# Performance work log

Measured on AMD Instinct MI355X. Metric: run time of the kernel, lower is better.

Reference implementation:

```python
"""Hybrid YOCO-style decoder trunk: gated linear attention (GLA) self-decoder layers followed by
forgetting-attention (FoX) cross-decoder layers that all read one shared K/V (plus shared forget-gate
cumulative sums) computed from the residual stream after the last GLA layer.
Each layer: macaron half-step SwiGLU -> token mixer -> half-step SwiGLU + gated per-layer input embedding,
every sub-layer wrapped in DeepNorm post-LayerNorm: x <- LN(alpha * x + sublayer(x)).

Inputs:  x (BATCH, SEQ, D_MODEL) float32, p (DEPTH, BATCH, SEQ, PLE_DIM) float32, plus weights.
Output:  (BATCH, SEQ, D_MODEL).
"""
import jax, jax.numpy as jnp
from jax import lax

D_MODEL = 1024
BATCH = 2
SEQ = 16384
DEPTH = 4

N_A = DEPTH // 2
N_B = DEPTH - N_A

GLA_HEADS = 4
GLA_KD = D_MODEL // 2
GLA_VD = D_MODEL
GLA_DK = GLA_KD // GLA_HEADS
GLA_DV = GLA_VD // GLA_HEADS
GLA_RANK = 16
GLA_TAU = 16.0
GLA_CHUNK = 64

FOX_HEADS = 16
FOX_HEAD_DIM = 64
FOX_WIDTH = FOX_HEADS * FOX_HEAD_DIM
FOX_BLOCK = 128

D_FF = 2816
PLE_DIM = 256
LN_EPS = 1e-5
DEEPNORM_ALPHA = (2 * DEPTH) ** 0.25
DEEPNORM_BETA = (8 * DEPTH) ** -0.25


def layer_norm(x, g, b):
    xf = x.astype(jnp.float32)
    mu = jnp.mean(xf, axis=-1, keepdims=True)
    var = jnp.mean(jnp.square(xf - mu), axis=-1, keepdims=True)
    return ((xf - mu) * lax.rsqrt(var + LN_EPS) * g + b).astype(x.dtype)


def swiglu(x, w_in, w_out):
    g, u = jnp.split(x @ w_in, 2, axis=-1)
    return (jax.nn.silu(g) * u) @ w_out


def _to_chunks(t, hd):
    b, s, _ = t.shape
    return t.reshape(b, s // GLA_CHUNK, GLA_CHUNK, GLA_HEADS, hd).transpose(0, 3, 1, 2, 4)


def gla_mixer(x, w_in, w_a2, b_a, gn_g, gn_b, w_o):
    """Chunked gated linear attention: S_t = diag(a_t) S_{t-1} + k_t^T v_t, o_t = q_t S_t."""
    bsz, s, _ = x.shape
    proj = x @ w_in
    q, k, v, r, a_lr = jnp.split(
        proj, [GLA_KD, 2 * GLA_KD, 2 * GLA_KD + GLA_VD, 2 * GLA_KD + 2 * GLA_VD], axis=-1)
    log_a = jax.nn.log_sigmoid((a_lr @ w_a2).astype(jnp.float32) + b_a) / GLA_TAU

    q = _to_chunks(q * (GLA_DK ** -0.5), GLA_DK)
    k = _to_chunks(k, GLA_DK)
    v = _to_chunks(v, GLA_DV)
    bcum = jnp.cumsum(_to_chunks(log_a, GLA_DK), axis=3)
    b_last = bcum[..., -1:, :]

    q_dec = q * jnp.exp(bcum)
    k_intra = k * jnp.exp(-bcum)
    k_state = k * jnp.exp(b_last - bcum)

    causal = jnp.tril(jnp.ones((GLA_CHUNK, GLA_CHUNK), dtype=bool))
    attn = jnp.einsum('bhncd,bhnsd->bhncs', q_dec, k_intra)
    attn = jnp.where(causal, attn, 0.0)
    o_intra = jnp.einsum('bhncs,bhnsv->bhncv', attn, v.astype(attn.dtype))

    def step(state, inp):
        q_c, k_c, v_c, dec_c = inp
        o_c = jnp.einsum('bhcd,bhdv->bhcv', q_c, state)
        state = state * dec_c[..., None] + jnp.einsum('bhcd,bhcv->bhdv', k_c, v_c.astype(state.dtype))
        return state, o_c

    state0 = jnp.zeros((bsz, GLA_HEADS, GLA_DK, GLA_DV), dtype=q_dec.dtype)
    xs = (jnp.moveaxis(q_dec, 2, 0), jnp.moveaxis(k_state, 2, 0),
          jnp.moveaxis(v, 2, 0), jnp.moveaxis(jnp.exp(b_last[..., 0, :]), 2, 0))
    _, o_inter = lax.scan(step, state0, xs)
    o = o_intra + jnp.moveaxis(o_inter, 0, 2)

    o = o.transpose(0, 2, 3, 1, 4).reshape(bsz, s, GLA_HEADS, GLA_DV)
    o = layer_norm(o, gn_g.reshape(GLA_HEADS, GLA_DV), gn_b.reshape(GLA_HEADS, GLA_DV))
    o = o.reshape(bsz, s, GLA_VD).astype(x.dtype) * jax.nn.silu(r)
    return o @ w_o


def fox_shared_kv(h, w_kvf, b_f):
    """Shared K, V and cumulative log forget gates for all FoX layers, from stream h."""
    bsz, s, _ = h.shape
    kvf = h @ w_kvf
    k, v, f_logit = jnp.split(kvf, [FOX_WIDTH, 2 * FOX_WIDTH], axis=-1)
    log_f = jax.nn.log_sigmoid(f_logit.astype(jnp.float32) + b_f)
    c = jnp.cumsum(log_f, axis=1).transpose(0, 2, 1)
    k = k.reshape(bsz, s, FOX_HEADS, FOX_HEAD_DIM).transpose(0, 2, 1, 3)
    v = v.reshape(bsz, s, FOX_HEADS, FOX_HEAD_DIM).transpose(0, 2, 1, 3)
    return k, v, c


def fox_mixer(x, k, v, c, w_in, w_o):
    """Forgetting attention: logit[t,s] = q_t.k_s/sqrt(d) + c_t - c_s (s <= t), softmax, output gate."""
    bsz, s, _ = x.shape
    q, g = jnp.split(x @ w_in, 2, axis=-1)
    q = (q * (FOX_HEAD_DIM ** -0.5)).reshape(bsz, s, FOX_HEADS, FOX_HEAD_DIM).transpose(0, 2, 1, 3)
    nb = s // FOX_BLOCK
    q_blocks = q.reshape(bsz, FOX_HEADS, nb, FOX_BLOCK, FOX_HEAD_DIM).transpose(2, 0, 1, 3, 4)
    c_blocks = c.reshape(bsz, FOX_HEADS, nb, FOX_BLOCK).transpose(2, 0, 1, 3)
    k_pos = jnp.arange(s)

    def one_block(args):
        qb, cb, start = args
        logits = jnp.einsum('bhqd,bhkd->bhqk', qb, k).astype(jnp.float32)
        logits = logits + cb[..., :, None] - c[:, :, None, :]
        q_pos = start + jnp.arange(FOX_BLOCK)
        logits = jnp.where(k_pos[None, :] <= q_pos[:, None], logits, -jnp.inf)
        probs = jax.nn.softmax(logits, axis=-1)
        return jnp.einsum('bhqk,bhkd->bhqd', probs.astype(v.dtype), v)

    o = lax.map(one_block, (q_blocks, c_blocks, jnp.arange(nb) * FOX_BLOCK))
    o = o.transpose(1, 0, 3, 2, 4).reshape(bsz, s, FOX_WIDTH)
    o = o * jax.nn.sigmoid(g)
    return o @ w_o


def setup_inputs(seed: int = 0) -> dict:
    key = jax.random.key(seed)
    ks = jax.random.split(key, 32)
    f32 = jnp.float32

    def nrm(k, shape, fan_in, scale=1.0):
        return jax.random.normal(k, shape, f32) * (scale * fan_in ** -0.5)

    def gain(k, shape):
        return 1.0 + 0.02 * jax.random.normal(k, shape, f32)

    def bias(k, shape):
        return 0.02 * jax.random.normal(k, shape, f32)

    gla_in_width = 2 * GLA_KD + 2 * GLA_VD + GLA_RANK
    return {
        "x": jax.random.normal(ks[0], (BATCH, SEQ, D_MODEL), f32),
        "p": jax.random.normal(ks[1], (DEPTH, BATCH, SEQ, PLE_DIM), f32),
        "ffn1_w_in": nrm(ks[2], (DEPTH, D_MODEL, 2 * D_FF), D_MODEL),
        "ffn1_w_out": nrm(ks[3], (DEPTH, D_FF, D_MODEL), D_FF, DEEPNORM_BETA),
        "ln1_g": gain(ks[4], (DEPTH, D_MODEL)),
        "ln1_b": bias(ks[5], (DEPTH, D_MODEL)),
        "gla_w_in": nrm(ks[6], (N_A, D_MODEL, gla_in_width), D_MODEL),
        "gla_w_a2": nrm(ks[7], (N_A, GLA_RANK, GLA_KD), GLA_RANK),
        "gla_b_a": bias(ks[8], (N_A, GLA_KD)),
        "gla_gn_g": gain(ks[9], (N_A, GLA_VD)),
        "gla_gn_b": bias(ks[10], (N_A, GLA_VD)),
        "gla_w_o": nrm(ks[11], (N_A, GLA_VD, D_MODEL), GLA_VD, DEEPNORM_BETA),
        "fox_w_kvf": nrm(ks[12], (D_MODEL, 2 * FOX_WIDTH + FOX_HEADS), D_MODEL),
        "fox_b_f": 2.0 + 2.0 * jax.random.uniform(ks[13], (FOX_HEADS,), f32),
        "fox_w_in": nrm(ks[14], (N_B, D_MODEL, 2 * FOX_WIDTH), D_MODEL),
        "fox_w_o": nrm(ks[15], (N_B, FOX_WIDTH, D_MODEL), FOX_WIDTH, DEEPNORM_BETA),
        "ln2_g": gain(ks[16], (DEPTH, D_MODEL)),
        "ln2_b": bias(ks[17], (DEPTH, D_MODEL)),
        "ffn2_w_in": nrm(ks[18], (DEPTH, D_MODEL, 2 * D_FF), D_MODEL),
        "ffn2_w_out": nrm(ks[19], (DEPTH, D_FF, D_MODEL), D_FF, DEEPNORM_BETA),
        "ple_w_gate": nrm(ks[20], (DEPTH, D_MODEL, D_MODEL), D_MODEL),
        "ple_w_proj": nrm(ks[21], (DEPTH, PLE_DIM, D_MODEL), PLE_DIM, DEEPNORM_BETA),
        "ln3_g": gain(ks[22], (DEPTH, D_MODEL)),
        "ln3_b": bias(ks[23], (DEPTH, D_MODEL)),
    }


def reference(x, p, ffn1_w_in, ffn1_w_out, ln1_g, ln1_b, gla_w_in, gla_w_a2, gla_b_a, gla_gn_g,
              gla_gn_b, gla_w_o, fox_w_kvf, fox_b_f, fox_w_in, fox_w_o, ln2_g, ln2_b,
              ffn2_w_in, ffn2_w_out, ple_w_gate, ple_w_proj, ln3_g, ln3_b):
    k_sh = v_sh = c_sh = None
    for i in range(DEPTH):
        if i == N_A:
            k_sh, v_sh, c_sh = fox_shared_kv(x, fox_w_kvf, fox_b_f)
        x = layer_norm(DEEPNORM_ALPHA * x + 0.5 * swiglu(x, ffn1_w_in[i], ffn1_w_out[i]),
                       ln1_g[i], ln1_b[i])
        if i < N_A:
            mix = gla_mixer(x, gla_w_in[i], gla_w_a2[i], gla_b_a[i], gla_gn_g[i], gla_gn_b[i], gla_w_o[i])
        else:
            j = i - N_A
            mix = fox_mixer(x, k_sh, v_sh, c_sh, fox_w_in[j], fox_w_o[j])
        x = layer_norm(DEEPNORM_ALPHA * x + mix, ln2_g[i], ln2_b[i])
        ple = jax.nn.sigmoid(x @ ple_w_gate[i]) * (p[i] @ ple_w_proj[i])
        x = layer_norm(DEEPNORM_ALPHA * x + 0.5 * swiglu(x, ffn2_w_in[i], ffn2_w_out[i]) + ple,
                       ln3_g[i], ln3_b[i])
    return x
```

## Files before the change

### kernel.hip

```cpp
#include <hip/hip_runtime.h>
#include <hip/hip_cooperative_groups.h>
#include <cstdio>
#include <cstdint>
namespace cg = cooperative_groups;
namespace pg8 {
#define PG8_LAS __attribute__((address_space(3)))
typedef unsigned short bf16_t;
typedef short bf16x8 __attribute__((ext_vector_type(8)));
typedef float f32x4 __attribute__((ext_vector_type(4)));
typedef unsigned u32x4 __attribute__((ext_vector_type(4)));
constexpr int BM = 256, BK = 64, HALF = 128, HTB = HALF * BK * 2  , STAGE_BYTES = 8 * HTB, NXCD = 8, WGM = 8;

__host__ __device__ __forceinline__ int lds_byte(int r, int c) { const int st = (r >> 4) * 2 + (c >> 5), rr = r & 15, cc = c & 31, ob = rr * 64 + cc * 2; return st * 1024 + (ob ^ (((ob >> 9) & 1) << 5)); }
__host__ __device__ __forceinline__ void stage_rc(int b, int& R, int& C) { const int st = b / 1024, sb = b % 1024, swz = sb ^ (((sb >> 9) & 1) << 5); R = (st >> 1) * 16 + swz / 64; C = (st & 1) * 32 + (swz % 64) / 2; }
__host__ __device__ __forceinline__ int perm32(int rho) { const int n = rho >> 4, i = rho & 15; return 8 * (i >> 2) + 4 * n + (i & 3); }

struct Unit { int pm, pn; };
struct Gemm { const bf16_t* A; const bf16_t* Bt; int M, N, K; };

struct StaticOrder {
    int nM, nN, nwg, G, c;
    __host__ __device__ void init(int M, int N, int G_, int c_) { nM = M / BM; nN = N / BM; nwg = nM * nN; G = G_; c = c_; }
    __host__ __device__ bool next(int i, Unit& u) const {
        const long L = (long)i * G + c; if (L >= nwg) return false;
// ... 420 lines not shown
  #define GAPB(MF,X,B) do{ MF; X[B]=EX(X[B]); X[B+1]=EX(X[B+1]); X[B+2]=EX(X[B+2]); X[B+3]=EX(X[B+3]); PIN(X); SBAR(); }while(0)
  #define VRD(i) do{ vlo[i]=vtr(vp_+(((i)>>2)*4096+((i)&3)*1024)); vhi[i]=vtr(vp_+(((i)>>2)*4096+((i)&3)*1024+512)); }while(0)
  #define KRD(G,j) do{ if(G){ kload2(kf,kp0+sl_next,j); SBAR(); } }while(0)
  #define STEP(C0,C1,P0,P1,t,GK,GV,GL) do{ SBAR(); \
    const lds_cptr vp_=vp0+sl_prev; \
    _Pragma("unroll") for(int r=0;r<16;++r){C0[r]-=mhat;C1[r]-=mhat;} \
    VRD(0); SBAR(); float sacc=(P0[0]+P0[1]); \
    GAPA(C0=__builtin_amdgcn_mfma_f32_32x32x16_bf16(kf[0],qr[0],C0,0,0,0), P0[2],P0[3],P0[4],P0[5],     pw0[0]=PKW(P0,0), pw0[1]=PKW(P0,2), pw0); \
    VRD(4); SBAR(); GAPA(C1=__builtin_amdgcn_mfma_f32_32x32x16_bf16(kf[1],qr[0],C1,0,0,0), P0[6],P0[7],P0[8],P0[9],     pw0[2]=PKW(P0,4), pw0[3]=PKW(P0,6), pw0); \
    VRD(1); SBAR(); GAPA(C0=__builtin_amdgcn_mfma_f32_32x32x16_bf16(kf[2],qr[1],C0,0,0,0),   P0[10],P0[11],P0[12],P0[13], pw1[0]=PKW(P0,8), pw1[1]=PKW(P0,10), pw1); \
    VRD(5); SBAR(); GAPA(C1=__builtin_amdgcn_mfma_f32_32x32x16_bf16(kf[3],qr[1],C1,0,0,0),   P0[14],P0[15],P1[0],P1[1],   pw1[2]=PKW(P0,12),pw1[3]=PKW(P0,14), pw1); \
    VRD(2); SBAR(); GAPA(C0=__builtin_amdgcn_mfma_f32_32x32x16_bf16(kf[4],qr[2],C0,0,0,0),   P1[2],P1[3],P1[4],P1[5],     pw2[0]=PKW(P1,0), pw2[1]=PKW(P1,2), pw2); \
    VRD(6); SBAR(); GAPA(C1=__builtin_amdgcn_mfma_f32_32x32x16_bf16(kf[5],qr[2],C1,0,0,0),   P1[6],P1[7],P1[8],P1[9],     pw2[2]=PKW(P1,4), pw2[3]=PKW(P1,6), pw2); \
    VRD(3); SBAR(); GAPA(C0=__builtin_amdgcn_mfma_f32_32x32x16_bf16(kf[6],qr[3],C0,0,0,0),   P1[10],P1[11],P1[12],P1[13], pw3[0]=PKW(P1,8), pw3[1]=PKW(P1,10), pw3); \
    VRD(7); SBAR(); GAPA(C1=__builtin_amdgcn_mfma_f32_32x32x16_bf16(kf[7],qr[3],C1,0,0,0),   P1[14],P1[15],0.f,0.f,       pw3[2]=PKW(P1,12),pw3[3]=PKW(P1,14), pw3); \
    l_reg+=sacc; \
    if(GV){LDB(P0,P1,(t)+1);} \
    if(GK){DMA_K((t)+3,sl_cur);} if(GV){DMA_V((t)+1,sl_next);} \
    CMASK(C0,C1,t); \
    { float a=MX3(C0[0],C0[1],C1[0]),b=MX3(C0[2],C0[3],C1[1]); a=MX3(a,C1[2],C1[3]); \
      _Pragma("unroll") for(int r=4;r<16;r+=4){a=MX3(a,C0[r],C0[r+1]);b=MX3(b,C0[r+2],C0[r+3]);a=MX3(a,C1[r],C1[r+1]);b=MX3(b,C1[r+2],C1[r+3]);} \
      float rm=__builtin_fmaxf(a,b); { auto rr=__builtin_amdgcn_permlane32_swap(__float_as_uint(rm),__float_as_uint(rm),false,false); rm=__builtin_fmaxf(__uint_as_float(rr[0]),__uint_as_float(rr[1])); } \
      resc=false; \
      if(__builtin_expect(__any(rm>(float)THRL),0)){ const float dl=__builtin_fmaxf(rm,0.f); mhat+=dl; \
        _Pragma("unroll") for(int r=0;r<16;++r){C0[r]-=dl;C1[r]-=dl;} \
        const float f=__builtin_amdgcn_exp2f(-dl); l_reg*=f; if(hi==0)wsf[r32]=f; resc=true; } } \
    SBAR(); \
    GAPB(o[0]=__builtin_amdgcn_mfma_f32_32x32x16_bf16(PAF(0),VFR(0),o[0],0,0,0), C0,0); \
    GAPB(o[1]=__builtin_amdgcn_mfma_f32_32x32x16_bf16(PAF(0),VFR(4),o[1],0,0,0), C0,4); \
    KRD(GL,0); GAPB(o[0]=__builtin_amdgcn_mfma_f32_32x32x16_bf16(PAF(1),VFR(1),o[0],0,0,0), C0,8); \
    KRD(GL,1); GAPB(o[1]=__builtin_amdgcn_mfma_f32_32x32x16_bf16(PAF(1),VFR(5),o[1],0,0,0), C0,12); \
    KRD(GL,2); GAPB(o[0]=__builtin_amdgcn_mfma_f32_32x32x16_bf16(PAF(2),VFR(2),o[0],0,0,0), C1,0); \
    KRD(GL,3); GAPB(o[1]=__builtin_amdgcn_mfma_f32_32x32x16_bf16(PAF(2),VFR(6),o[1],0,0,0), C1,4); \
    GAPB(o[0]=__builtin_amdgcn_mfma_f32_32x32x16_bf16(PAF(3),VFR(3),o[0],0,0,0), C1,8); \
    GAPB(o[1]=__builtin_amdgcn_mfma_f32_32x32x16_bf16(PAF(3),VFR(7),o[1],0,0,0), C1,12); \
    }while(0)
  int t=1;
  #undef CMASK
  #define CMASK(P0,P1,t) do{}while(0)
  for(;t+5<NT;t+=2){
    STEP(pB0,pB1,pA0,pA1,t,true,true,true);     WAIT_BAR(2); RESC(); ROT();
    STEP(pA0,pA1,pB0,pB1,t+1,true,true,true);   WAIT_BAR(2); RESC(); ROT();
  }
  #undef CMASK
  #define CMASK(P0,P1,t) do{int jb_=(t)-(NT-4); if(jb_>=0)cmask(P0,P1,jb_,qrel,hi);}while(0)
  #define ENDW(tt) do{ if((tt)+3<NT){WAIT_BAR(2);} else if((tt)+2<NT){WAIT_BAR(1);} else {WAIT_BAR(0);} }while(0)
  for(;t+1<NT;t+=2){
    STEP(pB0,pB1,pA0,pA1,t,(t+3<NT),(t+1<NT),(t+1<NT));       ENDW(t);   RESC(); ROT();
    STEP(pA0,pA1,pB0,pB1,t+1,(t+4<NT),(t+2<NT),(t+2<NT));     ENDW(t+1); RESC(); ROT();
  }
  STEP(pB0,pB1,pA0,pA1,NT-1,false,false,false); RESC();
  { float sacc=pB0[0]+pB0[1]; _Pragma("unroll") for(int r=2;r<16;++r)sacc+=pB0[r]; _Pragma("unroll") for(int r=0;r<16;++r)sacc+=pB1[r]; l_reg+=sacc;
    pw0=(u32x4){PKW(pB0,0),PKW(pB0,2),PKW(pB0,4),PKW(pB0,6)};pw1=(u32x4){PKW(pB0,8),PKW(pB0,10),PKW(pB0,12),PKW(pB0,14)};pw2=(u32x4){PKW(pB1,0),PKW(pB1,2),PKW(pB1,4),PKW(pB1,6)};pw3=(u32x4){PKW(pB1,8),PKW(pB1,10),PKW(pB1,12),PKW(pB1,14)};
    SBAR(); pv(o,vb0+sl_cur,PAF(0),PAF(1),PAF(2),PAF(3)); }
  #undef PKW
  #undef PAF
  #undef VFR
  #undef PIN
  #undef MX3
  #undef GAPA
  #undef GAPB
  #undef EX
  #undef VRD
  #undef KRD
  #undef STEP
  #undef ENDW
  {auto rr=__builtin_amdgcn_permlane32_swap(__float_as_uint(l_reg),__float_as_uint(l_reg),false,false);l_reg=__uint_as_float(rr[0])+__uint_as_float(rr[1]);}
  if(hi==0)wsf[32+r32]=l_reg;asm volatile("s_waitcnt lgkmcnt(0)":::"memory");
  float rli[16];
  #pragma unroll
  for(int r=0;r<16;++r)rli[r]=__builtin_amdgcn_rcpf(wsf[32+crow(r,hi)]);
  bf16*Ow=O+(rowbase+q0+wid*QBLK)*DM+h*D;
  { bf16*stg=(bf16*)(shm+LDS_OST)+wid*2048;
    #pragma unroll
    for(int r=0;r<16;++r){const int orow=crow(r,hi);
      #pragma unroll
      for(int d0=0;d0<2;++d0)stg[orow*64+d0*32+r32]=__float2bfloat16(o[d0][r]*rli[r]);}
    asm volatile("s_waitcnt lgkmcnt(0)":::"memory");
    const bf16*Gw=Gt+(rowbase+q0+wid*QBLK)*DM+h*D;
    #pragma unroll
    for(int i=0;i<4;++i){const int row=i*8+(lane>>3),ch=lane&7; u32x4 v=*(const u32x4*)(stg+row*64+ch*8); const u32x4 gq=*(const u32x4*)(Gw+(long)row*DM+ch*8);
      #pragma unroll
      for(int e=0;e<4;++e){ const float o0=__uint_as_float(v[e]<<16),o1=__uint_as_float(v[e]&0xffff0000u),g0=__uint_as_float(gq[e]<<16),g1=__uint_as_float(gq[e]&0xffff0000u);
        const float s0=__builtin_amdgcn_rcpf(1.f+__builtin_amdgcn_exp2f(-1.4426950408889634f*g0)),s1=__builtin_amdgcn_rcpf(1.f+__builtin_amdgcn_exp2f(-1.4426950408889634f*g1));
        v[e]=cvtpk_s(o0*s0,o1*s1); }
      ATTN_STORE16(Ow+(long)row*DM+ch*8,v);} }
  asm volatile("s_waitcnt lgkmcnt(0)\n\ts_barrier":::"memory");
  #undef DMA_K
  #undef DMA_V
  #undef LDB
  #undef CMASK
  #undef START
  #undef RESC
  #undef ROT
}
constexpr int ATTN_LDS_BYTES=LDS_BYTES;
struct AttnTensors { const bf16* Q; const bf16* K; const bf16* V; bf16* O; const bf16* G; const float* C; float kmax; };
struct AttnUnit { int bh; int qb; };
struct StaticOrder {
  int vcu,G;
  __device__ __forceinline__ explicit StaticOrder(int grid,int block):vcu((grid%8==0)?(block%8)*(grid/8)+block/8:block),G(grid){}
  __device__ __forceinline__ bool next(int i,AttnUnit&u)const{
    if(G==256){ if(i>=8)return false; const int s=vcu&7; u.bh=vcu>>3; const int qi=i*8+((i&1)?7-s:s); u.qb=NQB-1-qi; return true; }
    const int L=i*G+vcu; if(L>=BATCH*NHEAD*NQB)return false; u.bh=L%(BATCH*NHEAD); u.qb=NQB-1-L/(BATCH*NHEAD); return true; }
  __device__ __forceinline__ void a_ready(const AttnUnit&)const{}
  __device__ __forceinline__ void done(const AttnUnit&)const{}
};
template<class Sched,int THRL=8> __device__ __forceinline__ void attn_phase(char*lds,const AttnTensors&T,const Sched&S){
  AttnUnit u;
  for(int i=0;S.next(i,u);++i){ S.a_ready(u); attn_unit<THRL>(u.bh/NHEAD,u.bh%NHEAD,u.qb,T.Q,T.K,T.V,T.O,T.G,T.C+(long)u.bh*SEQ,T.kmax,lds); S.done(u); }
}
#undef SBAR
#undef WAIT_BAR
}
#ifndef PG8_SP2
#define PG8_SP2 true
#endif
#ifndef PG8_ALIGN
#define PG8_ALIGN true
#endif
constexpr int NWAVES = 8;
constexpr int SEQL = 16384, NB = 2, M = NB * SEQL, D = 1024, FF = 2816, PLE = 256, DEPTH = 4;
constexpr int GLA_IN = 3088, GLA_INP = 3328, KVF_N = 2064, KVF_NP = 2304;
constexpr int NCH = SEQL / 64;
constexpr float LN_EPS = 1e-5f;
constexpr float DN_ALPHA = 1.681792830507429f;
constexpr size_t MiB = 1u << 20;
constexpr size_t WS_W = 1 * MiB, WS_XB = 50 * MiB, WS_AR = 114 * MiB, WS_END = (114 + 476) * MiB;
constexpr size_t OW_F1IN = 0, OW_F1OUT = 5767168, OW_F2IN = 8650752, OW_F2OUT = 14417920, OW_PG = 17301504, OW_PP = 18350080, OW_MIXIN = 18612224, OW_MIXO = 22020096, OW_KVF = 23068672;
constexpr size_t AR_H = 0, AR_PB = 176 * MiB, AR_PLE = 280 * MiB, AR_KSH = 344 * MiB, AR_VSH = 408 * MiB, AR_CSH = 472 * MiB, AR_FLOG = 474 * MiB;
constexpr size_t AR_GQ = 0, AR_GK = 32 * MiB, AR_GV = 64 * MiB, AR_GR = 128 * MiB, AR_GA = 192 * MiB, AR_GD = 194 * MiB, AR_GKT = 196 * MiB, AR_GVT = 228 * MiB, AR_GST = 292 * MiB;
constexpr size_t AR_FQ = 0, AR_FG = 64 * MiB;
constexpr int LDS_BYTES = 150016;
static_assert(attn_body::ATTN_LDS_BYTES <= LDS_BYTES && pg8::STAGE_BYTES <= LDS_BYTES, "LDS map");

#define LAS __attribute__((address_space(3)))
typedef unsigned short bf16;
typedef unsigned v4u __attribute__((ext_vector_type(4)));
typedef unsigned v2u __attribute__((ext_vector_type(2)));
typedef float f32x4 __attribute__((ext_vector_type(4)));
typedef float f32x16 __attribute__((ext_vector_type(16)));
typedef short bf16x8 __attribute__((ext_vector_type(8)));
typedef short bf16x4 __attribute__((ext_vector_type(4)));
#define LDS_WAIT() asm volatile("s_waitcnt lgkmcnt(0)" ::: "memory")
__device__ __forceinline__ unsigned pk2(float lo, float hi) { typedef float f2 __attribute__((ext_vector_type(2))); typedef __bf16 b2 __attribute__((ext_vector_type(2))); f2 v = {lo, hi}; b2 b = __builtin_convertvector(v, b2); return __builtin_bit_cast(unsigned, b); }
__device__ __forceinline__ float bflo(unsigned w) { return __uint_as_float(w << 16); }
__device__ __forceinline__ float bfhi(unsigned w) { return __uint_as_float(w & 0xffff0000u); }
template <int O> __device__ __forceinline__ float swz_xor(float v) { return __int_as_float(__builtin_amdgcn_ds_swizzle(__float_as_int(v), (O << 10) | 0x1f)); }
__device__ __forceinline__ float half_sum(float v) { auto rr = __builtin_amdgcn_permlane32_swap(__float_as_uint(v), __float_as_uint(v), false, false); return __uint_as_float(rr[0]) + __uint_as_float(rr[1]); }
__device__ __forceinline__ float half_max(float v) { auto rr = __builtin_amdgcn_permlane32_swap(__float_as_uint(v), __float_as_uint(v), false, false); return fmaxf(__uint_as_float(rr[0]), __uint_as_float(rr[1])); }
__device__ __forceinline__ float wave_sum(float v) { v += swz_xor<1>(v); v += swz_xor<2>(v); v += swz_xor<4>(v); v += swz_xor<8>(v); v += swz_xor<16>(v); return half_sum(v); }
__device__ __forceinline__ float wave_max(float v) { v = fmaxf(v, swz_xor<1>(v)); v = fmaxf(v, swz_xor<2>(v)); v = fmaxf(v, swz_xor<4>(v)); v = fmaxf(v, swz_xor<8>(v)); v = fmaxf(v, swz_xor<16>(v)); return half_max(v); }

struct Args { const float* in[24]; float* out; unsigned char* ws; };

struct Frame {
    unsigned char* lds; unsigned char* ws; unsigned char* ar;
    int tid, lane, wave, G, gw, NGW, bx;
};

__device__ __forceinline__ void tr_item(const float* __restrict__ W, int K, int N, int nblk, bf16* __restrict__ WT, int mode, float* scr, int item, int lane) {
    const int kb = item / nblk, nb = item % nblk, k0 = 64 * kb, n0 = 32 * nb;
    const int nn = n0 + (lane & 31); const bool ok = nn < N;
#pragma unroll 8
    for (int i = 0; i < 32; ++i) { const int kk = 2 * i + (lane >> 5); scr[kk * 33 + (lane & 31)] = ok ? W[(size_t)(k0 + kk) * N + nn] : 0.f; }
    LDS_WAIT();
    const int c = lane & 7;
#pragma unroll
    for (int j = 0; j < 4; ++j) { const int n = (lane >> 3) + 8 * j; const float* s = scr + (8 * c) * 33 + n;
        v4u o; o.x = pk2(s[0 * 33], s[1 * 33]); o.y = pk2(s[2 * 33], s[3 * 33]); o.z = pk2(s[4 * 33], s[5 * 33]); o.w = pk2(s[6 * 33], s[7 * 33]);
        const int gn = n0 + n; int drow = gn;
        if (mode) drow = (gn < FF) ? (gn / 128) * 256 + (gn % 128) : ((gn - FF) / 128) * 256 + 128 + ((gn - FF) % 128);
        *(v4u*)(WT + (size_t)drow * K + k0 + 8 * c) = o; }
    LDS_WAIT();
}
__device__ __forceinline__ void convert_weights(const Frame& F, const float* w_f1in, const float* w_f2in, const float* w_f1out, const float* w_f2out, const float* w_pg, const float* w_pp, const float* w_glain, const float* w_foxin, const float* w_glao, const float* w_foxo, const float* w_kvf, int L, bool with_kvf) {
    float* scr = (float*)(F.lds + F.wave * 16384);
    bf16* Wb = (bf16*)(F.ws + WS_W);
    const int I0 = 16 * 176, I1 = 44 * 32, I4 = 16 * 32, I5 = 4 * 32, I6 = (L < 2) ? 16 * (GLA_INP / 32) : 16 * 64, I7 = 16 * 32, I8 = with_kvf ? 16 * (KVF_NP / 32) : 0;
    const int NIT = 2 * I0 + 2 * I1 + I4 + I5 + I6 + I7 + I8;
    for (int it = F.gw; it < NIT; it += F.NGW) {
        int r = it;
        if (r < I0) { tr_item(w_f1in + (size_t)L * D * 2 * FF, D, 2 * FF, 176, Wb + OW_F1IN, 1, scr, r, F.lane); continue; } r -= I0;
        if (r < I0) { tr_item(w_f2in + (size_t)L * D * 2 * FF, D, 2 * FF, 176, Wb + OW_F2IN, 1, scr, r, F.lane); continue; } r -= I0;
        if (r < I1) { tr_item(w_f1out + (size_t)L * FF * D, FF, D, 32, Wb + OW_F1OUT, 0, scr, r, F.lane); continue; } r -= I1;
        if (r < I1) { tr_item(w_f2out + (size_t)L * FF * D, FF, D, 32, Wb + OW_F2OUT, 0, scr, r, F.lane); continue; } r -= I1;
        if (r < I4) { tr_item(w_pg + (size_t)L * D * D, D, D, 32, Wb + OW_PG, 0, scr, r, F.lane); continue; } r -= I4;
        if (r < I5) { tr_item(w_pp + (size_t)L * PLE * D, PLE, D, 32, Wb + OW_PP, 0, scr, r, F.lane); continue; } r -= I5;
        if (r < I6) { if (L < 2) tr_item(w_glain + (size_t)L * D * GLA_IN, D, GLA_IN, GLA_INP / 32, Wb + OW_MIXIN, 0, scr, r, F.lane);
                      else tr_item(w_foxin + (size_t)(L - 2) * D * 2048, D, 2048, 64, Wb + OW_MIXIN, 0, scr, r, F.lane); continue; } r -= I6;
        if (r < I7) { tr_item((L < 2) ? w_glao + (size_t)L * D * D : w_foxo + (size_t)(L - 2) * D * D, D, D, 32, Wb + OW_MIXO, 0, scr, r, F.lane); continue; } r -= I7;
        tr_item(w_kvf, D, KVF_N, KVF_NP / 32, Wb + OW_KVF, 0, scr, r, F.lane);
    }
}
__device__ __forceinline__ void cvt_rows(const Frame& F, const float* __restrict__ src, bf16* __restrict__ dst, size_t n) {
    const size_t nthr = (size_t)F.G * 512, t0 = (size_t)F.bx * 512 + F.tid;
    for (size_t i = t0 * 8; i < n; i += nthr * 8) {
        const f32x4 a = *(const f32x4*)(src + i), b = *(const f32x4*)(src + i + 4);
        v4u o; o.x = pk2(a[0], a[1]); o.y = pk2(a[2], a[3]); o.z = pk2(b[0], b[1]); o.w = pk2(b[2], b[3]);
        *(v4u*)(dst + i) = o;
    }
}
__device__ __forceinline__ void ln_phase(const Frame& F, const float* __restrict__ g, const float* __restrict__ bta, float* X, bf16* XB) {
    f32x4 gv[4], bv[4];
#pragma unroll
    for (int j = 0; j < 4; ++j) { gv[j] = ((const f32x4*)g)[F.lane + 64 * j]; bv[j] = ((const f32x4*)bta)[F.lane + 64 * j]; }
    for (int m = F.gw; m < M; m += F.NGW) {
        f32x4* xr = (f32x4*)(X + (size_t)m * D) + F.lane;
        f32x4 v[4]; float s = 0.f;
#pragma unroll
        for (int j = 0; j < 4; ++j) { v[j] = xr[64 * j]; s += (v[j][0] + v[j][1]) + (v[j][2] + v[j][3]); }
        const float mean = wave_sum(s) * (1.f / D); float s2 = 0.f;
#pragma unroll
        for (int j = 0; j < 4; ++j) { v[j] = v[j] - mean; s2 += (v[j][0] * v[j][0] + v[j][1] * v[j][1]) + (v[j][2] * v[j][2] + v[j][3] * v[j][3]); }
        const float rstd = 1.f / sqrtf(wave_sum(s2) * (1.f / D) + LN_EPS);
        v2u* o8 = (v2u*)(XB + (size_t)m * D) + F.lane;
#pragma unroll
        for (int j = 0; j < 4; ++j) { const f32x4 y = v[j] * rstd * gv[j] + bv[j]; xr[64 * j] = y; v2u w; w.x = pk2(y[0], y[1]); w.y = pk2(y[2], y[3]); o8[64 * j] = w; }
    }
}
__device__ __forceinline__ void cumsum_phase(const Frame& F, const float* __restrict__ flog, float* __restrict__ cs) {
    float* sh = (float*)F.lds;
    for (int u = F.bx; u < NB * 16; u += F.G) {
        const int b = u >> 4, h = u & 15; const float* src = flog + ((size_t)b * SEQL + (size_t)F.tid * 32) * 16 + h;
        float tot = 0.f;
#pragma unroll 8
        for (int i = 0; i < 32; ++i) tot += src[i * 16];
        __syncthreads();
        sh[F.tid] = tot;
        __syncthreads();
        float pre = 0.f;
        for (int i = 0; i < F.tid; ++i) pre += sh[i];
        float* dst = cs + (size_t)u * SEQL + F.tid * 32;
#pragma unroll 8
        for (int i = 0; i < 32; ++i) { pre += src[i * 16]; dst[i] = pre; }
    }
}
__device__ __forceinline__ void kmax_phase(const Frame& F, const bf16* __restrict__ KS, unsigned* cell) {
    float mx = 0.f;
    for (int m = F.gw; m < M; m += F.NGW) {
        const v4u a = *(const v4u*)(KS + (size_t)m * D + F.lane * 16), b = *(const v4u*)(KS + (size_t)m * D + F.lane * 16 + 8);
        float ss = 0.f;
#pragma unroll
        for (int e = 0; e < 4; ++e) { const float x0 = bflo(a[e]), x1 = bfhi(a[e]), y0 = bflo(b[e]), y1 = bfhi(b[e]); ss += x0 * x0 + x1 * x1 + y0 * y0 + y1 * y1; }
        ss += swz_xor<1>(ss); ss += swz_xor<2>(ss);
        mx = fmaxf(mx, ss);
    }
    mx = wave_max(mx);
    if (F.lane == 0) atomicMax(cell, __float_as_uint(mx));
}
__device__ __forceinline__ unsigned f2bf1(float x) { return pk2(x, 0.f) & 0xffffu; }
#define MFMA32(a, b, c) __builtin_amdgcn_mfma_f32_32x32x16_bf16((a), (b), (c), 0, 0, 0)
#define MFMA16(a, b, c) __builtin_amdgcn_mfma_f32_16x16x32_bf16((a), (b), (c), 0, 0, 0)
__device__ __forceinline__ void gla_prep(const Frame& F, const float* __restrict__ wa2, const float* __restrict__ ba) {
    bf16* GQ = (bf16*)(F.ar + AR_GQ); bf16* GK = (bf16*)(F.ar + AR_GK); const bf16* GV = (const bf16*)(F.ar + AR_GV); const float* GA = (const float*)(F.ar + AR_GA);
    float* GD = (float*)(F.ar + AR_GD); bf16* GKT = (bf16*)(F.ar + AR_GKT); bf16* GVT = (bf16*)(F.ar + AR_GVT);
    float* sa = (float*)F.lds; bf16* sv = (bf16*)(F.lds + 4096);
    const int j = F.tid;
    float w[16];
#pragma unroll
    for (int m = 0; m < 16; ++m) w[m] = wa2[m * 512 + j];
    const float bj = ba[j];
    for (int cu = F.bx; cu < NB * NCH; cu += F.G) {
        const size_t m0 = (size_t)cu * 64;
        __syncthreads();
        if (F.tid < 256) ((f32x4*)sa)[F.tid] = ((const f32x4*)(GA + m0 * 16))[F.tid];
        __syncthreads();
        float cum = 0.f; unsigned kt[32];
#pragma unroll
        for (int r = 0; r < 64; ++r) {
            const f32x4 a0 = ((const f32x4*)sa)[r * 4], a1 = ((const f32x4*)sa)[r * 4 + 1], a2 = ((const f32x4*)sa)[r * 4 + 2], a3 = ((const f32x4*)sa)[r * 4 + 3];
            float z = bj;
            z += a0[0] * w[0] + a0[1] * w[1] + a0[2] * w[2] + a0[3] * w[3];
            z += a1[0] * w[4] + a1[1] * w[5] + a1[2] * w[6] + a1[3] * w[7];
            z += a2[0] * w[8] + a2[1] * w[9] + a2[2] * w[10] + a2[3] * w[11];
            z += a3[0] * w[12] + a3[1] * w[13] + a3[2] * w[14] + a3[3] * w[15];
            cum += pg8::flogsig(z) * 0.0625f;
            const float e = __expf(cum), ei = __expf(-cum);
            const size_t o = (m0 + r) * 512 + j;
            GQ[o] = (bf16)f2bf1(bflo((unsigned)GQ[o]) * e);
            const unsigned kb = f2bf1(bflo((unsigned)GK[o]) * ei);
            GK[o] = (bf16)kb;
            if (r & 1) kt[r >> 1] |= kb << 16; else kt[r >> 1] = kb;
        }
        GD[(size_t)cu * 512 + j] = __expf(cum);
        v4u* kd = (v4u*)(GKT + ((size_t)cu * 512 + j) * 64);
#pragma unroll
        for (int i = 0; i < 8; ++i) { v4u t; t.x = kt[4 * i]; t.y = kt[4 * i + 1]; t.z = kt[4 * i + 2]; t.w = kt[4 * i + 3]; kd[i] = t; }
        for (int h = 0; h < 4; ++h) {
            __syncthreads();
#pragma unroll
            for (int i = 0; i < 4; ++i) { const int q = F.tid + 512 * i, row = q >> 5, cc = q & 31;
                *(v4u*)(sv + row * 264 + cc * 8) = *(const v4u*)(GV + (m0 + row) * 1024 + h * 256 + cc * 8); }
            __syncthreads();
            const int c = F.tid & 255, half = F.tid >> 8;
            unsigned vt[16];
#pragma unroll
            for (int s = 0; s < 16; ++s) vt[s] = (unsigned)sv[(half * 32 + 2 * s) * 264 + c] | ((unsigned)sv[(half * 32 + 2 * s + 1) * 264 + c] << 16);
            v4u* vd = (v4u*)(GVT + ((size_t)cu * 1024 + h * 256 + c) * 64 + half * 32);
#pragma unroll
            for (int i = 0; i < 4; ++i) { v4u t; t.x = vt[4 * i]; t.y = vt[4 * i + 1]; t.z = vt[4 * i + 2]; t.w = vt[4 * i + 3]; vd[i] = t; }
        }
    }
}
__device__ __forceinline__ void gla_scan(const Frame& F) {
    const bf16* GKT = (const bf16*)(F.ar + AR_GKT); const bf16* GVT = (const bf16*)(F.ar + AR_GVT); const float* GD = (const float*)(F.ar + AR_GD); bf16* GST = (bf16*)(F.ar + AR_GST);
    if (F.wave < 4) {
        const int l15 = F.lane & 15, l4 = F.lane >> 4;
        for (int wt = F.bx * 4 + F.wave; wt < 1024; wt += F.G * 4) {
            const int bh = wt >> 7, ib = (wt >> 4) & 7, cb = wt & 15, b = bh >> 2, h = bh & 3;
            const bf16* kp = GKT + ((size_t)b * NCH * 512 + h * 128 + ib * 16 + l15) * 64 + 8 * l4;
            const bf16* vp = GVT + ((size_t)b * NCH * 1024 + h * 256 + cb * 16 + l15) * 64 + 8 * l4;
            const float* dp = GD + (size_t)b * NCH * 512 + h * 128 + ib * 16 + 4 * l4;
            bf16* sp = GST + ((size_t)bh * NCH * 256 + cb * 16 + l15) * 128 + ib * 16 + 4 * l4;
            f32x4 S = {0.f, 0.f, 0.f, 0.f};
            bf16x8 ka[8][2], vb[8][2]; f32x4 dd[8];
#define SC_LOAD(u, n) do { ka[u][0] = *(const bf16x8*)(kp + (size_t)(n) * 32768); ka[u][1] = *(const bf16x8*)(kp + (size_t)(n) * 32768 + 32); \
                           vb[u][0] = *(const bf16x8*)(vp + (size_t)(n) * 65536); vb[u][1] = *(const bf16x8*)(vp + (size_t)(n) * 65536 + 32); \
                           dd[u] = *(const f32x4*)(dp + (size_t)(n) * 512); } while (0)
#pragma unroll
            for (int u = 0; u < 8; ++u) SC_LOAD(u, u);
            for (int n0 = 0; n0 < NCH; n0 += 8) {
#pragma unroll
                for (int u = 0; u < 8; ++u) {
                    const int n = n0 + u;
                    v2u st; st.x = pk2(S[0], S[1]); st.y = pk2(S[2], S[3]);
                    *(v2u*)(sp + (size_t)n * 32768) = st;
                    S = MFMA16(ka[u][0], vb[u][0], S); S = MFMA16(ka[u][1], vb[u][1], S);
                    S = S * dd[u];
                    if (n + 8 < NCH) SC_LOAD(u, n + 8);
                }
            }
#undef SC_LOAD
        }
    }
}
__device__ __forceinline__ void gla_out(const Frame& F, const float* __restrict__ gng, const float* __restrict__ gnb) {
    const bf16* GQ = (const bf16*)(F.ar + AR_GQ); const bf16* GK = (const bf16*)(F.ar + AR_GK); const bf16* GVT = (const bf16*)(F.ar + AR_GVT);
    const bf16* GST = (const bf16*)(F.ar + AR_GST); const bf16* GR = (const bf16*)(F.ar + AR_GR); bf16* OG = (bf16*)(F.ar + AR_GV);
    float* red = (float*)F.lds;
    const int lane = F.lane, r32 = lane & 31, hi = lane >> 5, w = F.wave;
    int par = 0;
    for (int uid = F.bx; uid < NB * NCH * 4; uid += F.G, par ^= 1) {
        const int cu = uid >> 2, h = uid & 3; const size_t m0 = (size_t)cu * 64;
        const int bh = (cu / NCH) * 4 + h, n = cu % NCH;
        f32x16 X00 = {}, X01 = {}, X11 = {};
        const bf16* qb = GQ + (m0 + r32) * 512 + h * 128 + 8 * hi;
        const bf16* kb = GK + (m0 + r32) * 512 + h * 128 + 8 * hi;
#pragma unroll
        for (int ks = 0; ks < 8; ++ks) {
            const bf16x8 q0 = *(const bf16x8*)(qb + ks * 16), q1 = *(const bf16x8*)(qb + 32 * 512 + ks * 16);
            const bf16x8 k0 = *(const bf16x8*)(kb + ks * 16), k1 = *(const bf16x8*)(kb + 32 * 512 + ks * 16);
            X00 = MFMA32(k0, q0, X00); X01 = MFMA32(k0, q1, X01); X11 = MFMA32(k1, q1, X11);
        }
#pragma unroll
        for (int reg = 0; reg < 16; ++reg) { const int sp = (reg & 3) + 8 * (reg >> 2) + 4 * hi; if (sp > r32) { X00[reg] = 0.f; X11[reg] = 0.f; } }
        bf16x8 B00[2], B01[2], B11[2];
#pragma unroll
        for (int sk = 0; sk < 2; ++sk) {
            v4u t;
            t.x = pk2(X00[8 * sk], X00[8 * sk + 1]); t.y = pk2(X00[8 * sk + 2], X00[8 * sk + 3]); t.z = pk2(X00[8 * sk + 4], X00[8 * sk + 5]); t.w = pk2(X00[8 * sk + 6], X00[8 * sk + 7]); B00[sk] = __builtin_bit_cast(bf16x8, t);
            t.x = pk2(X01[8 * sk], X01[8 * sk + 1]); t.y = pk2(X01[8 * sk + 2], X01[8 * sk + 3]); t.z = pk2(X01[8 * sk + 4], X01[8 * sk + 5]); t.w = pk2(X01[8 * sk + 6], X01[8 * sk + 7]); B01[sk] = __builtin_bit_cast(bf16x8, t);
            t.x = pk2(X11[8 * sk], X11[8 * sk + 1]); t.y = pk2(X11[8 * sk + 2], X11[8 * sk + 3]); t.z = pk2(X11[8 * sk + 4], X11[8 * sk + 5]); t.w = pk2(X11[8 * sk + 6], X11[8 * sk + 7]); B11[sk] = __builtin_bit_cast(bf16x8, t);
        }
        f32x16 o0 = {}, o1 = {};
        const bf16* vtp = GVT + ((size_t)cu * 1024 + h * 256 + 32 * w + r32) * 64 + 4 * hi;
#pragma unroll
        for (int stp = 0; stp < 2; ++stp)
#pragma unroll
            for (int sk = 0; sk < 2; ++sk) {
                const v2u lo = *(const v2u*)(vtp + 32 * stp + 16 * sk), hh = *(const v2u*)(vtp + 32 * stp + 16 * sk + 8);
                v4u t; t.x = lo.x; t.y = lo.y; t.z = hh.x; t.w = hh.y; const bf16x8 Av = __builtin_bit_cast(bf16x8, t);
                if (stp == 0) { o0 = MFMA32(Av, B00[sk], o0); o1 = MFMA32(Av, B01[sk], o1); } else { o1 = MFMA32(Av, B11[sk], o1); }
            }
        const bf16* stq = GST + (((size_t)bh * NCH + n) * 256 + 32 * w + r32) * 128 + 8 * hi;
#pragma unroll
        for (int ks = 0; ks < 8; ++ks) {
            const bf16x8 As = *(const bf16x8*)(stq + ks * 16);
            const bf16x8 q0 = *(const bf16x8*)(qb + ks * 16), q1 = *(const bf16x8*)(qb + 32 * 512 + ks * 16);
            o0 = MFMA32(As, q0, o0); o1 = MFMA32(As, q1, o1);
        }
        float s0 = 0.f, q0s = 0.f, s1 = 0.f, q1s = 0.f;
#pragma unroll
        for (int reg = 0; reg < 16; ++reg) { s0 += o0[reg]; q0s += o0[reg] * o0[reg]; s1 += o1[reg]; q1s += o1[reg] * o1[reg]; }
        s0 = half_sum(s0); q0s = half_sum(q0s); s1 = half_sum(s1); q1s = half_sum(q1s);
        if (hi == 0) { float* rp = red + ((par * 8 + w) * 64 + r32) * 2; rp[0] = s0; rp[1] = q0s; rp[64] = s1; rp[65] = q1s; }
        __syncthreads();
        float mean[2], rstd[2];
#pragma unroll
        for (int st = 0; st < 2; ++st) { float ts = 0.f, tq = 0.f;
#pragma unroll
            for (int ww = 0; ww < 8; ++ww) { const float* rp = red + ((par * 8 + ww) * 64 + 32 * st + r32) * 2; ts += rp[0]; tq += rp[1]; }
            mean[st] = ts * (1.f / 256.f); const float var = fmaxf(tq * (1.f / 256.f) - mean[st] * mean[st], 0.f); rstd[st] = 1.f / sqrtf(var + LN_EPS); }
#pragma unroll
        for (int st = 0; st < 2; ++st) {
            const size_t row = m0 + 32 * st + r32;
#pragma unroll
            for (int g = 0; g < 4; ++g) {
                const int gl = h * 256 + 32 * w + 8 * g + 4 * hi;
                const f32x4 gg = *(const f32x4*)(gng + gl), bb = *(const f32x4*)(gnb + gl);
                const v2u rr = *(const v2u*)(GR + row * 1024 + gl);
                const float rv[4] = {bflo(rr.x), bfhi(rr.x), bflo(rr.y), bfhi(rr.y)};
                float y[4];
#pragma unroll
                for (int jj = 0; jj < 4; ++jj) { const float ov = (st == 0) ? o0[4 * g + jj] : o1[4 * g + jj];
                    y[jj] = ((ov - mean[st]) * rstd[st] * gg[jj] + bb[jj]) * (rv[jj] * pg8::fsigmoid(rv[jj])); }
                v2u ow; ow.x = pk2(y[0], y[1]); ow.y = pk2(y[2], y[3]);
                *(v2u*)(OG + row * 1024 + gl) = ow;
            }
        }
    }
}
__global__ void __launch_bounds__(NWAVES * 64, 2) yoco_fwd(Args a) {
    extern __shared__ __attribute__((aligned(16))) unsigned char lds_raw[];
    cg::grid_group grid = cg::this_grid();
    Frame F;
    F.lds = lds_raw; F.ws = a.ws; F.ar = a.ws + WS_AR;
    F.tid = threadIdx.x; F.lane = F.tid & 63; F.wave = __builtin_amdgcn_readfirstlane(F.tid >> 6); F.bx = blockIdx.x;
    F.G = gridDim.x; F.gw = blockIdx.x * NWAVES + F.wave; F.NGW = F.G * NWAVES;
    {
        const float** const tab0 = (const float**)(a.ws + 64);
        if (F.tid == 0 && blockIdx.x == 0) {
            tab0[0] = a.in[0]; tab0[1] = a.in[1]; tab0[2] = a.in[2]; tab0[3] = a.in[3]; tab0[4] = a.in[4]; tab0[5] = a.in[5]; tab0[6] = a.in[6]; tab0[7] = a.in[7];
            tab0[8] = a.in[8]; tab0[9] = a.in[9]; tab0[10] = a.in[10]; tab0[11] = a.in[11]; tab0[12] = a.in[12]; tab0[13] = a.in[13]; tab0[14] = a.in[14]; tab0[15] = a.in[15];
            *(unsigned*)(a.ws + 1024) = 0u;
            tab0[16] = a.in[16]; tab0[17] = a.in[17]; tab0[18] = a.in[18]; tab0[19] = a.in[19]; tab0[20] = a.in[20]; tab0[21] = a.in[21]; tab0[22] = a.in[22]; tab0[23] = a.in[23];
        }
    }
#define TAB(i) (tab[(i)])
    convert_weights(F, a.in[2], a.in[18], a.in[3], a.in[19], a.in[20], a.in[21], a.in[6], a.in[14], a.in[11], a.in[15], a.in[12], 0, true);
    cvt_rows(F, a.in[0], (bf16*)(a.ws + WS_XB), (size_t)M * D);
    grid.sync();

    volatile int* const ctl = (volatile int*)(lds_raw + LDS_BYTES - 16);
    if (threadIdx.x == 0) ctl[0] = 0;
    __syncthreads();
    for (;;) {
        {
            const int step = __builtin_amdgcn_readfirstlane(ctl[0]);
            if (step >= 49) break;
            const int L = (step < 13) ? 0 : (step < 26 ? 1 : (step < 38 ? 2 : 3));
            const int st = step - ((L == 0) ? 0 : (L == 1 ? 13 : (L == 2 ? 26 : 38)));
            const unsigned long long prog = (L < 2) ? 0xCBA9876543210ull : (L == 2 ? 0xCBA987FE210Dull : 0xCBA987FE210ull);
            const int code = (int)((prog >> (4 * st)) & 15ull);
#define STEP_FRAME() \
            const unsigned char* ka = (const unsigned char*)__builtin_amdgcn_kernarg_segment_ptr(); \
            unsigned char* ws = *(unsigned char* const volatile*)(ka + 25 * 8); float* X = *(float* const volatile*)(ka + 24 * 8); \
            F.lds = lds_raw; F.ws = ws; F.ar = ws + WS_AR; \
            { int t_ = threadIdx.x, b_ = blockIdx.x, g_ = gridDim.x; asm volatile("" : "+v"(t_), "+s"(b_), "+s"(g_)); F.tid = t_; F.bx = b_; F.G = g_; } \
            F.lane = F.tid & 63; F.wave = __builtin_amdgcn_readfirstlane(F.tid >> 6); \
            F.gw = F.bx * NWAVES + F.wave; F.NGW = F.G * NWAVES; \
            LAS unsigned char* lds3 = (LAS unsigned char*)lds_raw; \
            const float** const tab = (const float**)(ws + 64); \
            bf16* const Wb = (bf16*)(ws + WS_W); bf16* const XB = (bf16*)(ws + WS_XB); bf16* const HB = (bf16*)(F.ar + AR_H); bf16* const PB = (bf16*)(F.ar + AR_PB); bf16* const PLEB = (bf16*)(F.ar + AR_PLE); \
            bf16* const KSH = (bf16*)(F.ar + AR_KSH); bf16* const VSH = (bf16*)(F.ar + AR_VSH); float* const CSH = (float*)(F.ar + AR_CSH); float* const FLOG = (float*)(F.ar + AR_FLOG); \
            (void)lds3; (void)tab; (void)Wb; (void)XB; (void)HB; (void)PB; (void)PLEB; (void)KSH; (void)VSH; (void)CSH; (void)FLOG; (void)X;
            switch (code) {
#ifndef NO_SWIGLU
            case 0: case 10: { STEP_FRAME()
#ifndef NO_PLE
                if (code == 10) {
                    pg8::Gemm g{XB, Wb + OW_PG, M, D, D}; pg8::StaticOrder S; S.init(M, D, F.G, F.bx);
                    pg8::EpiPle E{PLEB};
                    pg8::gemm_phase<pg8::EpiPle, pg8::StaticOrder, PG8_ALIGN, PG8_SP2>(lds3, g, S, E);
                }
#endif
                pg8::Gemm g{XB, Wb + (code == 0 ? OW_F1IN : OW_F2IN), M, 2 * FF, D}; pg8::StaticOrder S; S.init(M, 2 * FF, F.G, F.bx);
                pg8::EpiSwiGLU E{HB, FF};
                pg8::gemm_phase<pg8::EpiSwiGLU, pg8::StaticOrder, PG8_ALIGN, PG8_SP2>(lds3, g, S, E);
            } break;
#endif
#ifndef NO_RES
            case 1: case 7: case 11: { STEP_FRAME()
                const bf16* A = (code == 7) ? ((L < 2) ? (const bf16*)(F.ar + AR_GV) : (const bf16*)(F.ar + AR_FQ)) : HB;
                const bf16* Wt = Wb + (code == 1 ? OW_F1OUT : (code == 7 ? OW_MIXO : OW_F2OUT));
                const int K = (code == 7) ? D : FF;
                const float* base = (L == 0 && code == 1) ? TAB(0) : X;
                pg8::Gemm g{A, Wt, M, D, K}; pg8::StaticOrder S; S.init(M, D, F.G, F.bx);
                pg8::EpiRes E{base, X, (code == 11) ? PLEB : nullptr, DN_ALPHA, (code == 7) ? 1.f : 0.5f};
                pg8::gemm_phase<pg8::EpiRes, pg8::StaticOrder, PG8_ALIGN, PG8_SP2>(lds3, g, S, E);
            } break;
#endif
#ifndef NO_LN
            case 2: case 8: case 12: { STEP_FRAME()
                const int gi = (code == 2) ? 4 : (code == 8 ? 16 : 22);
                ln_phase(F, TAB(gi) + L * D, TAB(gi + 1) + L * D, X, XB);
                if (code == 2 && L == 2) { cumsum_phase(F, FLOG, CSH); kmax_phase(F, KSH, (unsigned*)(ws + 1024)); }
                if (code == 8) cvt_rows(F, TAB(1) + (size_t)L * M * PLE, PB, (size_t)M * PLE);
                if (code == 12 && L + 1 < DEPTH) convert_weights(F, TAB(2), TAB(18), TAB(3), TAB(19), TAB(20), TAB(21), TAB(6), TAB(14), TAB(11), TAB(15), TAB(12), L + 1, false);
            } break;
#endif
#ifndef NO_SPLIT
            case 3: case 9: case 13: case 14: { STEP_FRAME()
                const int mode = (code == 3) ? 0 : (code == 9 ? 1 : (code == 13 ? 2 : 3));
                const pg8::Gemm g{(code == 9) ? PB : XB, Wb + (code == 9 ? OW_PP : (code == 13 ? OW_KVF : OW_MIXIN)), M, (code == 3) ? GLA_INP : (code == 9 ? D : (code == 13 ? KVF_NP : 2048)), (code == 9) ? PLE : D};
                const pg8::EpiSplit E{F.ar, mode, TAB(13)};
                pg8::StaticOrder S; S.init(g.M, g.N, F.G, F.bx);
                pg8::gemm_phase<pg8::EpiSplit, pg8::StaticOrder, PG8_ALIGN, PG8_SP2>(lds3, g, S, E);
            } break;
#endif
#ifndef NO_PREP
            case 4: { STEP_FRAME() gla_prep(F, TAB(7) + (size_t)L * 16 * 512, TAB(8) + L * 512); } break;
#endif
#ifndef NO_SCAN
            case 5: { STEP_FRAME() gla_scan(F); } break;
#endif
#ifndef NO_OUT
            case 6: { STEP_FRAME() gla_out(F, TAB(9) + L * D, TAB(10) + L * D); } break;
#endif
#ifndef NO_ATTN
            case 15: { STEP_FRAME()
                const attn_body::AttnTensors AT{(const attn_body::bf16*)(F.ar + AR_FQ), (const attn_body::bf16*)KSH, (const attn_body::bf16*)VSH, (attn_body::bf16*)(F.ar + AR_FQ),
                                                (const attn_body::bf16*)(F.ar + AR_FG), CSH, sqrtf(*(const float*)(ws + 1024))};
                const attn_body::StaticOrder S((int)F.G, F.bx);
                attn_body::attn_phase<attn_body::StaticOrder>((char*)lds_raw, AT, S);
            } break;
#endif
            default: break;
            }
        }
        if (threadIdx.x == 0) ctl[0] = ctl[0] + 1;
        grid.sync();
    }
}

extern "C" void kernel_launch(void* const* d_in, const int* in_sizes, int n_in, void* d_out, int out_size, void* d_ws, size_t ws_size, hipStream_t stream) {
    static int grid = 0;
    if (grid == 0) {
        if (n_in != 24 || out_size != M * D || ws_size < WS_END) { fprintf(stderr, "kernel_launch: unexpected shapes (n_in %d, out %d, ws %zu)\n", n_in, out_size, ws_size); grid = -1; return; }
        int dev = 0, cus = 0, per_cu = 0;
        if (hipGetDevice(&dev) != hipSuccess || hipDeviceGetAttribute(&cus, hipDeviceAttributeMultiprocessorCount, dev) != hipSuccess) { grid = -1; return; }
        if (hipFuncSetAttribute((const void*)yoco_fwd, hipFuncAttributeMaxDynamicSharedMemorySize, LDS_BYTES) != hipSuccess) { fprintf(stderr, "kernel_launch: hipFuncSetAttribute failed\n"); grid = -1; return; }
        if (hipOccupancyMaxActiveBlocksPerMultiprocessor(&per_cu, (const void*)yoco_fwd, NWAVES * 64, LDS_BYTES) != hipSuccess || per_cu < 1) per_cu = 1;
        (void)hipGetLastError();
        grid = cus * per_cu;
    }
    if (grid < 0) return;
    Args a{};
    for (int i = 0; i < 24; ++i) a.in[i] = (const float*)d_in[i];
    a.out = (float*)d_out; a.ws = (unsigned char*)d_ws;
    void* args[] = {&a};
    const hipError_t e = hipLaunchCooperativeKernel((const void*)yoco_fwd, dim3(grid), dim3(NWAVES * 64), args, LDS_BYTES, stream);
    if (e != hipSuccess) fprintf(stderr, "kernel_launch: cooperative launch failed: %s (grid %d)\n", hipGetErrorString(e), grid);
}
```

Measured before the change: 9.781 ms.

## Replace cooperative grid.sync with hierarchical per-XCD atomic barrier between steps

Replaces the cooperative-groups grid.sync between the 49 phase steps with a custom two-level barrier. Blocks first synchronize inside their XCD on per-XCD counters, then one leader per XCD meets the others on a top-level counter. The barrier uses relaxed agent-scope atomics with explicit release/acquire fences, plus a spin timeout that breaks out on stall. The aim is to cut grid-wide barrier latency from cross-XCD atomic contention. The risks are subtle memory-ordering bugs and a timeout path that could silently skip synchronization; several PROBE_ macros for timing experiments are also added but are off by default.

```diff
diff --git a/kernel.hip b/kernel.hip
--- a/kernel.hip
+++ b/kernel.hip
@@ -596,6 +596,74 @@
 __device__ __forceinline__ float wave_sum(float v) { v += swz_xor<1>(v); v += swz_xor<2>(v); v += swz_xor<4>(v); v += swz_xor<8>(v); v += swz_xor<16>(v); return half_sum(v); }
 __device__ __forceinline__ float wave_max(float v) { v = fmaxf(v, swz_xor<1>(v)); v = fmaxf(v, swz_xor<2>(v)); v = fmaxf(v, swz_xor<4>(v)); v = fmaxf(v, swz_xor<8>(v)); v = fmaxf(v, swz_xor<16>(v)); return half_max(v); }
 
+#define XB_TMO      128
+#define XB_XCNT(j)  (256  + 64 * (j))
+#define XB_XSUB(j)  (1280 + 64 * (j))
+#define XB_XGEN(j)  (2304 + 64 * (j))
+#define XB_TOP      3328
+#define XB_TOPGEN   3392
+#define XCD_BAR_WORDS 3456
+#define XB_SPIN_CAP (1u << 18)
+
+__device__ __forceinline__ unsigned xb_ld(unsigned* p)              { return __hip_atomic_load(p, __ATOMIC_RELAXED, __HIP_MEMORY_SCOPE_AGENT); }
+__device__ __forceinline__ unsigned xb_add(unsigned* p, unsigned v) { return __hip_atomic_fetch_add(p, v, __ATOMIC_RELAXED, __HIP_MEMORY_SCOPE_AGENT); }
+__device__ __forceinline__ unsigned xb_xcc_id() { return (unsigned)__builtin_amdgcn_s_getreg((3 << 11) | 20) & 0xFu; }
+#define XB_SPIN(cond, bar) do { unsigned _sp = 0; while (cond) { __builtin_amdgcn_s_sleep(1); \
+    if ((++_sp & 255u) == 0u) { if (xb_ld(&(bar)[XB_TMO])) break; if (_sp > XB_SPIN_CAP) { atomicAdd(&(bar)[XB_TMO], 1u); break; } } } } while (0)
+
+struct XcdBarrier {
+    unsigned* bar; unsigned x;
+    volatile LAS unsigned* st;
+};
+
+__device__ __forceinline__ XcdBarrier xcd_barrier_post(unsigned* bar, volatile LAS unsigned* st) {
+    XcdBarrier b; b.bar = bar; b.x = xb_xcc_id(); b.st = st;
+    if (threadIdx.x == 0) (void)xb_add(&bar[XB_XCNT(b.x)], 1u);
+    return b;
+}
+__device__ __forceinline__ void xcd_barrier_complete(unsigned* bar, unsigned x, unsigned& nloc, unsigned& nx) {
+    const unsigned G = gridDim.x * gridDim.y * gridDim.z;
+    unsigned sum, cnt, mine, sp = 0u;
+    for (;;) {
+        sum = 0u; cnt = 0u; mine = 0u;
+#pragma unroll
+        for (unsigned j = 0; j < 16; ++j) { const unsigned c = xb_ld(&bar[XB_XCNT(j)]); sum += c; cnt += (c > 0u) ? 1u : 0u; mine = (j == x) ? c : mine; }
+        if (sum == G) break;
+        __builtin_amdgcn_s_sleep(1);
+        if ((++sp & 255u) == 0u) { if (xb_ld(&bar[XB_TMO])) break; if (sp > XB_SPIN_CAP) { atomicAdd(&bar[XB_TMO], 1u); break; } }
+    }
+    nloc = mine > 0u ? mine : 1u; nx = cnt > 0u ? cnt : 1u;
+}
+
+__device__ __forceinline__ void xcd_barrier(const XcdBarrier& b) {
+    asm volatile("s_waitcnt vmcnt(0)" ::: "memory");
+    __syncthreads();
+    if (threadIdx.x == 0) {
+        unsigned* bar = b.bar;
+        __builtin_amdgcn_s_waitcnt(0);
+        unsigned nloc = b.st[0], nx = b.st[1];
+        if (nloc == 0u) { xcd_barrier_complete(bar, b.x, nloc, nx); b.st[0] = nloc; b.st[1] = nx; }
+        const unsigned old = xb_add(&bar[XB_XSUB(b.x)], 1u);
+        const unsigned gen = old / nloc;
+        if (old + 1u == (gen + 1u) * nloc) {
+            __builtin_amdgcn_fence(__ATOMIC_RELEASE, "agent");
+            asm volatile("s_waitcnt vmcnt(0)" ::: "memory");
+            const unsigned og = xb_add(&bar[XB_TOP], 1u);
+            const unsigned tg = og / nx;
+            if (og + 1u == (tg + 1u) * nx) xb_add(&bar[XB_TOPGEN], 1u);
+            else XB_SPIN(xb_ld(&bar[XB_TOPGEN]) == tg, bar);
+            __builtin_amdgcn_fence(__ATOMIC_ACQUIRE, "agent");
+            xb_add(&bar[XB_XGEN(b.x)], 1u);
+            asm volatile("s_waitcnt vmcnt(0)" ::: "memory");
+        } else {
+            XB_SPIN(xb_ld(&bar[XB_XGEN(b.x)]) == gen, bar);
+            __builtin_amdgcn_fence(__ATOMIC_ACQUIRE, "agent");
+            asm volatile("s_waitcnt vmcnt(0)" ::: "memory");
+        }
+    }
+    __syncthreads();
+}
+
 struct Args { const float* in[24]; float* out; unsigned char* ws; };
 
 struct Frame {
@@ -871,14 +939,17 @@
             tab0[16] = a.in[16]; tab0[17] = a.in[17]; tab0[18] = a.in[18]; tab0[19] = a.in[19]; tab0[20] = a.in[20]; tab0[21] = a.in[21]; tab0[22] = a.in[22]; tab0[23] = a.in[23];
         }
     }
+    if (blockIdx.x == 0) for (int i = threadIdx.x; i < XCD_BAR_WORDS; i += NWAVES * 64) ((unsigned*)(a.ws + 4096))[i] = 0u;
 #define TAB(i) (tab[(i)])
     convert_weights(F, a.in[2], a.in[18], a.in[3], a.in[19], a.in[20], a.in[21], a.in[6], a.in[14], a.in[11], a.in[15], a.in[12], 0, true);
     cvt_rows(F, a.in[0], (bf16*)(a.ws + WS_XB), (size_t)M * D);
     grid.sync();
 
     volatile int* const ctl = (volatile int*)(lds_raw + LDS_BYTES - 16);
-    if (threadIdx.x == 0) ctl[0] = 0;
+    volatile LAS unsigned* const bst = (volatile LAS unsigned*)((LAS unsigned char*)lds_raw + LDS_BYTES - 32);
+    if (threadIdx.x == 0) { ctl[0] = 0; bst[0] = 0u; bst[1] = 0u; }
     __syncthreads();
+    (void)xcd_barrier_post((unsigned*)(a.ws + 4096), bst);
     for (;;) {
         {
             const int step = __builtin_amdgcn_readfirstlane(ctl[0]);
@@ -911,6 +982,9 @@
 #endif
                 pg8::Gemm g{XB, Wb + (code == 0 ? OW_F1IN : OW_F2IN), M, 2 * FF, D}; pg8::StaticOrder S; S.init(M, 2 * FF, F.G, F.bx);
                 pg8::EpiSwiGLU E{HB, FF};
+#ifdef PROBE_DOUBLE_SWIGLU
+                for (int rep_ = 0; rep_ < 2; ++rep_)
+#endif
                 pg8::gemm_phase<pg8::EpiSwiGLU, pg8::StaticOrder, PG8_ALIGN, PG8_SP2>(lds3, g, S, E);
             } break;
 #endif
@@ -947,10 +1021,18 @@
             case 4: { STEP_FRAME() gla_prep(F, TAB(7) + (size_t)L * 16 * 512, TAB(8) + L * 512); } break;
 #endif
 #ifndef NO_SCAN
-            case 5: { STEP_FRAME() gla_scan(F); } break;
+            case 5: { STEP_FRAME() gla_scan(F);
+#ifdef PROBE_DOUBLE_SCAN
+                gla_scan(F);
+#endif
+            } break;
 #endif
 #ifndef NO_OUT
-            case 6: { STEP_FRAME() gla_out(F, TAB(9) + L * D, TAB(10) + L * D); } break;
+            case 6: { STEP_FRAME() gla_out(F, TAB(9) + L * D, TAB(10) + L * D);
+#ifdef PROBE_DOUBLE_OUT
+                gla_out(F, TAB(9) + L * D, TAB(10) + L * D);
+#endif
+            } break;
 #endif
 #ifndef NO_ATTN
             case 15: { STEP_FRAME()
@@ -964,7 +1046,16 @@
             }
         }
         if (threadIdx.x == 0) ctl[0] = ctl[0] + 1;
+#ifdef USE_CG_SYNC
         grid.sync();
+#else
+        { const unsigned char* ka2 = (const unsigned char*)__builtin_amdgcn_kernarg_segment_ptr();
+          XcdBarrier xb; xb.bar = (unsigned*)(*(unsigned char* const volatile*)(ka2 + 25 * 8) + 4096); xb.x = xb_xcc_id(); xb.st = (volatile LAS unsigned*)((LAS unsigned char*)lds_raw + LDS_BYTES - 32);
+          xcd_barrier(xb); }
+#endif
+#ifdef PROBE_DOUBLE_SYNC
+        grid.sync(); grid.sync(); grid.sync(); grid.sync();
+#endif
     }
 }
 
```

Result: faster. 8.967 ms (-8.3%).
